# Performance work log

Hardware: AMD Instinct MI355X
Metric: run time of the kernel (lower is better)

Reference implementation:

```python
import math
import jax, jax.numpy as jnp
from jax import lax
import numpy as np

D_MODEL = 1024
BATCH = 32
SEQ = 256
DEPTH = 2
DEC_BATCH = 4
DEC_SEQ = 4096

GRID_W = 64
CHUNK = 64
SUB = 16
EPS = 1e-6
D_FF = 2816
N_DIR = 2
N_BRANCH = 3
M_HEADS = 4
M_DK = 64
M_DV = 128
G_HEADS = 4
G_DK = 64
G_DV = 128
G_RANK = 16
G_TEMP = 16.0
H_HEADS = 4
H_DE = 64
H_DV = 128
MIX_W = 512

IN_SIZES = (
    M_HEADS * M_DK, M_HEADS * M_DK, M_HEADS * M_DV, M_HEADS * M_DV, N_DIR * 2 * M_HEADS,
    G_HEADS * G_DK, G_HEADS * G_DK, G_HEADS * G_DV, G_HEADS * G_DV, N_DIR * G_RANK,
    H_HEADS * H_DE, N_DIR * H_HEADS * H_DE, H_HEADS * H_DV, H_HEADS * H_DV,
    N_BRANCH * D_MODEL,
)
IN_COLS = sum(IN_SIZES)


def rmsnorm(x, w):
    x32 = x.astype(jnp.float32)
    y = x32 * lax.rsqrt(jnp.mean(x32 * x32, axis=-1, keepdims=True) + EPS)
    return y.astype(x.dtype) * w


def head_rmsnorm(x, w, n_heads):
    b, t, wd = x.shape
    xh = x.reshape(b, t, n_heads, wd // n_heads).astype(jnp.float32)
    xh = xh * lax.rsqrt(jnp.mean(xh * xh, axis=-1, keepdims=True) + EPS)
    return xh.reshape(b, t, wd) * w.astype(jnp.float32)


def to_heads(x, n_heads):
    b, t, _ = x.shape
    return x.reshape(b, t, n_heads, -1).transpose(0, 2, 1, 3)


def from_heads(x):
    b, h, t, d = x.shape
    return x.transpose(0, 2, 1, 3).reshape(b, t, h * d)


def dir_stack(fwd, bwd):
    return jnp.concatenate([fwd, jnp.flip(bwd, axis=2)], axis=1)


def dir_merge(o, n_heads):
    return o[:, :n_heads] + jnp.flip(o[:, n_heads:], axis=2)


def to_chunks(x):
    b, h, t = x.shape[:3]
    x = x.reshape(b, h, t // CHUNK, CHUNK, *x.shape[3:])
    return jnp.moveaxis(x, 2, 0)


def from_chunks(y):
    y = jnp.moveaxis(y, 0, 2)
    b, h, n, l = y.shape[:4]
    return y.reshape(b, h, n * l, *y.shape[4:])


def gated_linear_scan(q, k, v, log_a, s0):
    nb = CHUNK // SUB
    tri = jnp.tril(jnp.ones((SUB, SUB), bool))
    blk_lower = jnp.tril(jnp.ones((nb, nb), bool), -1)

    def step(s, inp):
        qc, kc, vc, la = inp
        b, h, l, dk = qc.shape
        dv = vc.shape[-1]
        g = jnp.cumsum(la, axis=2)
        o_inter = jnp.einsum('bhld,bhde->bhle', qc * jnp.exp(g), s)
        qs = qc.reshape(b, h, nb, SUB, dk)
        ks = kc.reshape(b, h, nb, SUB, dk)
        gs = g.reshape(b, h, nb, SUB, dk)
        vs = vc.reshape(b, h, nb, SUB, dv)
        g_end = gs[:, :, :, -1]
        q_off = qs[:, :, :, None] * jnp.exp(jnp.minimum(gs[:, :, :, None] - g_end[:, :, None, :, None], 0.0))
        k_off = ks * jnp.exp(g_end[:, :, :, None] - gs)
        a_off = jnp.einsum('bhijtd,bhjsd->bhijts', q_off, k_off) * blk_lower[:, :, None, None]
        o_off = jnp.einsum('bhijts,bhjse->bhite', a_off, vs)
        decay = jnp.exp(jnp.minimum(gs[:, :, :, :, None] - gs[:, :, :, None, :], 0.0))
        a_diag = jnp.einsum('bhntd,bhntsd,bhnsd->bhnts', qs, decay, ks) * tri
        o_diag = jnp.einsum('bhnts,bhnse->bhnte', a_diag, vs)
        o = o_inter + (o_off + o_diag).reshape(b, h, l, dv)
        g_last = g[:, :, -1]
        s_new = jnp.exp(g_last)[..., None] * s + jnp.einsum(
            'bhld,bhle->bhde', kc * jnp.exp(g_last[:, :, None] - g), vc)
        return s_new, o

    s_fin, o = lax.scan(step, s0, (to_chunks(q), to_chunks(k), to_chunks(v), to_chunks(log_a)))
    return from_chunks(o), s_fin


def mlstm_scan(q, k, v, log_i, log_f, c0, n0, m0):
    tri = jnp.tril(jnp.ones((CHUNK, CHUNK), bool))

    def step(carry, inp):
        c, n, m = carry
        qc, kc, vc, lic, lfc = inp
        b = jnp.cumsum(lfc, axis=-1)
        d = jnp.where(tri, b[..., :, None] - b[..., None, :] + lic[..., None, :], -jnp.inf)
        inter = b + m[..., None]
        m_t = jnp.maximum(inter, jnp.max(d, axis=-1))
        w = jnp.exp(d - m_t[..., None])
        sc = jnp.einsum('bhtd,bhsd->bhts', qc, kc) * w
        e_inter = jnp.exp(inter - m_t)
        num = jnp.einsum('bhts,bhse->bhte', sc, vc) + e_inter[..., None] * jnp.einsum('bhtd,bhde->bhte', qc, c)
        den = jnp.sum(sc, axis=-1) + e_inter * jnp.einsum('bhtd,bhd->bht', qc, n)
        h = num / jnp.maximum(jnp.abs(den), jnp.exp(-m_t))[..., None]
        b_last = b[..., -1]
        lw = b_last[..., None] - b + lic
        m_new = jnp.maximum(b_last + m, jnp.max(lw, axis=-1))
        ws = jnp.exp(lw - m_new[..., None])
        dec = jnp.exp(b_last + m - m_new)
        c_new = dec[..., None, None] * c + jnp.einsum('bhs,bhsd,bhse->bhde', ws, kc, vc)
        n_new = dec[..., None] * n + jnp.einsum('bhs,bhsd->bhd', ws, kc)
        return (c_new, n_new, m_new), h

    (c1, n1, m1), h = lax.scan(step, (c0, n0, m0), (to_chunks(q), to_chunks(k), to_chunks(v),
                                                  to_chunks(log_i), to_chunks(log_f)))
    return from_chunks(h), (c1, n1, m1)


def swiglu(h, w_in, w_out):
    gate, up = jnp.split(jnp.einsum('btd,df->btf', h, w_in), 2, axis=-1)
    return jnp.einsum('btf,fd->btd', jax.nn.silu(gate) * up, w_out)


def grid_position(n_tokens):
    rows = n_tokens // GRID_W
    quarter = D_MODEL // 4
    freqs = jnp.exp(-math.log(10000.0) * jnp.arange(quarter, dtype=jnp.float32) / quarter)
    r = jnp.arange(rows, dtype=jnp.float32)[:, None] * freqs
    cl = jnp.arange(GRID_W, dtype=jnp.float32)[:, None] * freqs
    r_emb = jnp.concatenate([jnp.sin(r), jnp.cos(r)], axis=-1)
    c_emb = jnp.concatenate([jnp.sin(cl), jnp.cos(cl)], axis=-1)
    emb = jnp.concatenate([jnp.broadcast_to(r_emb[:, None], (rows, GRID_W, D_MODEL // 2)),
                           jnp.broadcast_to(c_emb[None], (rows, GRID_W, D_MODEL // 2))], axis=-1)
    return emb.reshape(rows * GRID_W, D_MODEL)


def mixer(h, st, w_in, gate_bias_m, gla_w_up, gla_b, lb, head_norm, w_branch, w_out):
    f32 = jnp.float32
    b, t, _ = h.shape
    proj = jnp.einsum('btd,dc->btc', h, w_in).astype(f32)
    split_at = [int(s) for s in np.cumsum(IN_SIZES)[:-1]]
    (mq, mk, mv, mo, mif, gq, gk, gv, gr, glr, hq, hf, hv, hg, mg) = jnp.split(proj, split_at, axis=-1)
    c0, n0, m0, sg0, sh0 = [s.astype(f32) for s in st]

    q = to_heads(mq, M_HEADS) * (M_DK ** -0.5)
    k = to_heads(mk, M_HEADS)
    v = to_heads(mv, M_HEADS)
    gates = mif.reshape(b, t, N_DIR, 2, M_HEADS) + gate_bias_m.astype(f32)
    log_i = gates[:, :, :, 0].transpose(0, 2, 3, 1)
    log_f = jax.nn.log_sigmoid(gates[:, :, :, 1]).transpose(0, 2, 3, 1)
    h_m, (c1, n1, m1) = mlstm_scan(dir_stack(q, q), dir_stack(k, k), dir_stack(v, v),
                                   dir_stack(log_i[:, 0], log_i[:, 1]), dir_stack(log_f[:, 0], log_f[:, 1]),
                                   c0, n0, m0)
    y_m = jax.nn.sigmoid(mo) * head_rmsnorm(from_heads(dir_merge(h_m, M_HEADS)), head_norm[0], M_HEADS)

    q = to_heads(gq, G_HEADS) * (G_DK ** -0.5)
    k = to_heads(gk, G_HEADS)
    v = to_heads(gv, G_HEADS)
    la = jax.nn.log_sigmoid(jnp.einsum('btzr,zrc->btzc', glr.reshape(b, t, N_DIR, G_RANK), gla_w_up.astype(f32))
                            + gla_b.astype(f32)) / G_TEMP
    o_g, sg1 = gated_linear_scan(dir_stack(q, q), dir_stack(k, k), dir_stack(v, v),
                                 dir_stack(to_heads(la[:, :, 0], G_HEADS), to_heads(la[:, :, 1], G_HEADS)), sg0)
    y_g = jax.nn.silu(gr) * head_rmsnorm(from_heads(dir_merge(o_g, G_HEADS)), head_norm[1], G_HEADS)

    z = hf.reshape(b, t, N_DIR, H_HEADS * H_DE)
    lb = lb.astype(f32)
    log_fh = jnp.log(lb + (1.0 - lb) * jax.nn.sigmoid(z))
    key_h = (1.0 - lb) * jax.nn.sigmoid(-z)
    q = to_heads(hq, H_HEADS)
    i_v = to_heads(jax.nn.silu(hv), H_HEADS)
    o_h, sh1 = gated_linear_scan(dir_stack(q, q),
                                 dir_stack(to_heads(key_h[:, :, 0], H_HEADS), to_heads(key_h[:, :, 1], H_HEADS)),
                                 dir_stack(i_v, i_v),
                                 dir_stack(to_heads(log_fh[:, :, 0], H_HEADS), to_heads(log_fh[:, :, 1], H_HEADS)),
                                 sh0)
    y_h = jax.nn.silu(hg) * head_rmsnorm(from_heads(dir_merge(o_h, H_HEADS)), head_norm[2], H_HEADS)

    ys = jnp.stack([y_m, y_g, y_h], axis=2).astype(h.dtype)
    branch = jnp.einsum('btnc,ncd->btnd', ys, w_branch)
    merge_gate = jax.nn.sigmoid(mg).reshape(b, t, N_BRANCH, D_MODEL).astype(h.dtype)
    out = jnp.einsum('btd,de->bte', jnp.sum(merge_gate * branch, axis=2), w_out)
    return out.astype(h.dtype), (c1, n1, m1, sg1, sh1)


def trunk_layer(x, mod, pos, st, norm_pre, norm_post, w_ffn_in, w_ffn_out, w_in, gate_bias_m,
                gla_w_up, gla_b, lb, head_norm, w_branch, w_out):
    md = [mod[:, :, i] for i in range(9)]

    def modulate(x_, i, j):
        return rmsnorm(x_, norm_pre[j]) * (1.0 + md[i + 1]) + md[i]

    h = modulate(x, 0, 0)
    x = x + 0.5 * md[2] * rmsnorm(swiglu(h, w_ffn_in[0], w_ffn_out[0]), norm_post[0])
    h = modulate(x, 3, 1)
    if pos is not None:
        h = h + pos
    y, st = mixer(h, st, w_in, gate_bias_m, gla_w_up, gla_b, lb, head_norm, w_branch, w_out)
    x = x + md[5] * rmsnorm(y, norm_post[1])
    h = modulate(x, 6, 2)
    x = x + 0.5 * md[8] * rmsnorm(swiglu(h, w_ffn_in[1], w_ffn_out[1]), norm_post[2])
    return x, st


def setup_inputs(seed: int = 0) -> dict:
    key = jax.random.key(seed)
    ks = jax.random.split(key, 23)

    def nrm(k, shape, s):
        return jax.random.normal(k, shape, jnp.float32) * s

    gb = nrm(ks[16], (DEPTH, N_DIR, 2, M_HEADS), 1.0)
    mlstm_gate_bias = gb * jnp.array([0.1, 0.5], jnp.float32)[:, None] + jnp.array([0.0, 3.0], jnp.float32)[:, None]
    return {
        "x_prompt": nrm(ks[0], (BATCH, SEQ, D_MODEL), 1.0),
        "x_sample": nrm(ks[1], (DEC_BATCH, DEC_SEQ, D_MODEL), 1.0),
        "c": nrm(ks[2], (DEC_BATCH, D_MODEL), 1.0),
# ... rest of the reference not shown
```

## Files before the change

kernel.hip:

```cpp
#include <hip/hip_runtime.h>
#include <hip/hip_cooperative_groups.h>
#include <cstdio>
#include <cstdint>
namespace cg = cooperative_groups;

namespace pg8 {
#define PG8_LAS __attribute__((address_space(3)))
typedef unsigned short bf16_t;
typedef short bf16x8 __attribute__((ext_vector_type(8)));
typedef float f32x4 __attribute__((ext_vector_type(4)));
typedef unsigned u32x4 __attribute__((ext_vector_type(4)));
typedef unsigned u32x2 __attribute__((ext_vector_type(2)));
constexpr int BM = 256, BK = 64, HALF = 128, HTB = HALF * BK * 2, STAGE_BYTES = 8 * HTB, NXCD = 8, WGM = 8;

__host__ __device__ __forceinline__ int lds_byte(int r, int c) { const int st = (r >> 4) * 2 + (c >> 5), rr = r & 15, cc = c & 31, ob = rr * 64 + cc * 2; return st * 1024 + (ob ^ (((ob >> 9) & 1) << 5)); }
__host__ __device__ __forceinline__ void stage_rc(int b, int& R, int& C) { const int st = b / 1024, sb = b % 1024, swz = sb ^ (((sb >> 9) & 1) << 5); R = (st >> 1) * 16 + swz / 64; C = (st & 1) * 32 + (swz % 64) / 2; }
__host__ __device__ __forceinline__ int perm32(int rho) { const int n = rho >> 4, i = rho & 15; return 8 * (i >> 2) + 4 * n + (i & 3); }

struct Unit { int pm, pn; };
template <int M_, int N_, int K_, int LDA_, int LDB_> struct GemmT { const bf16_t* A; const bf16_t* Bt; static constexpr int M = M_, N = N_, K = K_, lda = LDA_, ldb = LDB_; };

template <int M_, int N_, int ADIV, int AMUL, int KS = 1> struct StaticOrderT {
    static constexpr int nM = M_ / BM, nN = N_ / BM, nwg = nM * nN;
    int G, c;
// ... 452 lines not shown
        for (int i = 0; i < 8; ++i) { const bf16_t* pr = P + (size_t)item_row(I, 8 * sg + i) * PN;
            const float z = bf2f(pr[C_HF + I.dir * 256 + ch]); const float sg_ = sigmoidf_(z);
            la[i] = (lb == 0.f) ? logsigf_(z) : __logf(lb + (1.0f - lb) * sg_);
            if (NEEDQ) qv[i] = bf2f(pr[C_HQ + ch]) * 1.0f;
            kv[i] = (1.0f - lb) * (1.0f - sg_); }
    }
}
template <bool NEEDQ>
__device__ __forceinline__ void load_mlstm(const Args& a, const bf16_t* P, const ItemInfo& I, int l, int d, int sg, float (&qv)[8], float (&kv)[8], float (&lf)[8], float (&li)[8]) {
    const float bi = inp(a, I_GB)[((l * 2 + I.dir) * 2 + 0) * 4 + I.head], bf_ = inp(a, I_GB)[((l * 2 + I.dir) * 2 + 1) * 4 + I.head];
#pragma unroll
    for (int i = 0; i < 8; ++i) { const bf16_t* pr = P + (size_t)item_row(I, 8 * sg + i) * PN;
        li[i] = bf2f(pr[C_MIF + I.dir * 8 + I.head]) + bi; lf[i] = logsigf_(bf2f(pr[C_MIF + I.dir * 8 + 4 + I.head]) + bf_);
        if (NEEDQ) qv[i] = bf2f(pr[C_MQ + I.head * 64 + d]) * 0.125f; kv[i] = bf2f(pr[C_MK + I.head * 64 + d]); }
}
__device__ __forceinline__ void stage_vT(const bf16_t* P, const ItemInfo& I, LAS bf16_t* Y, int pitch, int tid) {
    const int s = tid >> 3, eg = tid & 7; const int vb = I.br == 0 ? C_MV : (I.br == 1 ? C_GV : C_HV);
    const bf16_t* pv = P + (size_t)item_row(I, s) * PN + vb + I.head * 128 + 16 * eg;
    const u32x4 v0 = *(const u32x4*)pv, v1 = *(const u32x4*)(pv + 8);
    const unsigned wds[8] = {v0.x, v0.y, v0.z, v0.w, v1.x, v1.y, v1.z, v1.w};
#pragma unroll
    for (int i = 0; i < 8; ++i) { float x0 = bflo(wds[i]), x1 = bfhi(wds[i]); if (I.br == 2) { x0 = siluf_(x0); x1 = siluf_(x1); }
        Y[(16 * eg + 2 * i) * pitch + s] = (bf16_t)f2bf(x0); Y[(16 * eg + 2 * i + 1) * pitch + s] = (bf16_t)f2bf(x1); }
}
__device__ __forceinline__ bf16x8 ldfrag(const LAS bf16_t* T, int pitch, int row0, int k0, int lane) { return *(const LAS bf16x8*)(T + (row0 + (lane & 15)) * pitch + k0 + 8 * (lane >> 4)); }

__device__ __forceinline__ void scan_s1(const Args& a, LAS unsigned char* lds, int l, int g, int it) {
    int tid_ = threadIdx.x; asm volatile("" : "+v"(tid_)); const int tid = tid_, d = tid & 63, lane = d, sg = __builtin_amdgcn_readfirstlane(tid >> 6);
    const ItemInfo I = item_info(g, it);
    const bf16_t* P = (const bf16_t*)(a.ws + WS_BIG);
    bf16_t* US = (bf16_t*)(a.ws + WS_BIG + BIG_US) + (size_t)it * 8192;
    float* DEC = (float*)(a.ws + WS_DEC) + (size_t)it * 64; float* SC = (float*)(a.ws + WS_SC) + (size_t)it * 4;
    LAS bf16_t* XT = (LAS bf16_t*)lds;
    LAS bf16_t* YV = (LAS bf16_t*)(lds + 9216);
    LAS float* TOT = (LAS float*)(lds + 9216 + 20736);
    LAS float* TMX = TOT + 512;
    float qv[8], kv[8], x0[8], x1[8];
    if (I.br == 0) {
        load_mlstm<false>(a, P, I, l, d, sg, qv, kv, x0, x1);
        float run = 0.f;
#pragma unroll
        for (int i = 0; i < 8; ++i) { run += x0[i]; x0[i] = run; }
        TOT[sg * 64 + d] = run; LDS_WAIT(); __syncthreads();
        float pre = 0.f, tot = 0.f;
#pragma unroll
        for (int w = 0; w < 8; ++w) { const float t = TOT[w * 64 + d]; if (w < sg) pre += t; tot += t; }
        float mx = -3.0e38f;
#pragma unroll
        for (int i = 0; i < 8; ++i) { x0[i] = tot - (pre + x0[i]) + x1[i]; mx = fmaxf(mx, x0[i]); }
        TMX[sg * 64 + d] = mx; LDS_WAIT(); __syncthreads();
        float mlw = -3.0e38f;
#pragma unroll
        for (int w = 0; w < 8; ++w) mlw = fmaxf(mlw, TMX[w * 64 + d]);
#pragma unroll
        for (int i = 0; i < 8; ++i) kv[i] *= __expf(x0[i] - mlw);
        if (tid == 0) { SC[0] = mlw; SC[1] = tot; }
        for (int idx = tid; idx < 16 * 64; idx += 512) YV[(128 + (idx >> 6)) * 72 + (idx & 63)] = (bf16_t)((idx >> 6) == 0 ? 0x3F80 : 0);
    } else {
        load_gated<false>(a, P, I, l, d, sg, qv, kv, x0);
        float run = 0.f;
#pragma unroll
        for (int i = 0; i < 8; ++i) { run += x0[i]; x0[i] = run; }
        TOT[sg * 64 + d] = run; LDS_WAIT(); __syncthreads();
        float pre = 0.f, tot = 0.f;
#pragma unroll
        for (int w = 0; w < 8; ++w) { const float t = TOT[w * 64 + d]; if (w < sg) pre += t; tot += t; }
#pragma unroll
        for (int i = 0; i < 8; ++i) kv[i] *= __expf(tot - (pre + x0[i]));
        if (sg == 0) DEC[d] = __expf(tot);
    }
    { u32x4 w; w.x = pk2(kv[0], kv[1]); w.y = pk2(kv[2], kv[3]); w.z = pk2(kv[4], kv[5]); w.w = pk2(kv[6], kv[7]); *(LAS u32x4*)(XT + d * 72 + 8 * sg) = w; }
    stage_vT(P, I, YV, 72, tid);
    LDS_WAIT(); __syncthreads();
    f32x4 acc[4];
#pragma unroll
    for (int mt = 0; mt < 4; ++mt) acc[mt] = (f32x4){0.f, 0.f, 0.f, 0.f};
#pragma unroll
    for (int ks = 0; ks < 2; ++ks) { const bf16x8 b = ldfrag(YV, 72, 16 * sg, 32 * ks, lane);
#pragma unroll
        for (int mt = 0; mt < 4; ++mt) acc[mt] = __builtin_amdgcn_mfma_f32_16x16x32_bf16(ldfrag(XT, 72, 16 * mt, 32 * ks, lane), b, acc[mt], 0, 0, 0); }
    { const int e = 16 * sg + (lane & 15);
#pragma unroll
      for (int mt = 0; mt < 4; ++mt) { u32x2 o; o.x = pk2(acc[mt][0], acc[mt][1]); o.y = pk2(acc[mt][2], acc[mt][3]); *(u32x2*)(US + e * 64 + 16 * mt + 4 * (lane >> 4)) = o; } }
    if (I.br == 0 && sg < 4) {
        f32x4 an = (f32x4){0.f, 0.f, 0.f, 0.f};
#pragma unroll
        for (int ks = 0; ks < 2; ++ks) an = __builtin_amdgcn_mfma_f32_16x16x32_bf16(ldfrag(XT, 72, 16 * sg, 32 * ks, lane), ldfrag(YV, 72, 128, 32 * ks, lane), an, 0, 0, 0);
        if ((lane & 15) == 0) { const int d0 = 16 * sg + 4 * (lane >> 4); DEC[d0] = an[0]; DEC[d0 + 1] = an[1]; DEC[d0 + 2] = an[2]; DEC[d0 + 3] = an[3]; }
    }
    __syncthreads();
}

__device__ __forceinline__ void scan_s2(const Args& a, int l, int g) {
    const int T = g < 2 ? 4096 : 256, NC = T >> 6, nseq = g < 2 ? 2 : 32, nslot = nseq * 24 * 1024;
    bf16_t* USb = (bf16_t*)(a.ws + WS_BIG + BIG_US); float* DECb = (float*)(a.ws + WS_DEC); float* SCb = (float*)(a.ws + WS_SC);
    int tid_ = threadIdx.x; asm volatile("" : "+v"(tid_));
    for (int slot = blockIdx.x * 512 + tid_; slot < nslot; slot += gridDim.x * 512) {
        const int sub = slot & 1023, stream = slot >> 10, hdb = stream % 24, seq = stream / 24, br = hdb >> 3, dir = (hdb >> 2) & 1, head = hdb & 3;
        const int e = sub >> 3, d0 = (sub & 7) * 8;
        float S[8], nst[8], mst = 0.f;
#pragma unroll
        for (int i = 0; i < 8; ++i) { S[i] = 0.f; nst[i] = 0.f; }
        if (g < 2) { const int b = g * 2 + seq; const size_t sidx = (size_t)((b * 2 + l) * 2 + dir) * 4 + head;
            const float* sp = (br == 0 ? inp(a, I_SC) : (br == 1 ? inp(a, I_SG) : inp(a, I_SH))) + sidx * 8192;
#pragma unroll
            for (int i = 0; i < 8; ++i) S[i] = sp[(d0 + i) * 128 + e];
            if (br == 0) { mst = inp(a, I_SM)[sidx];
#pragma unroll
                for (int i = 0; i < 8; ++i) nst[i] = inp(a, I_SN)[sidx * 64 + d0 + i]; } }
        const bool nrow = (br == 0) && (e == 0);
        for (int c0 = 0; c0 < NC; c0 += 4) {
            u32x4 ub[4]; f32x4 q0[4], q1[4]; float m0[4], m1[4];
#pragma unroll
            for (int j = 0; j < 4; ++j) { const size_t it = (size_t)(seq * NC + c0 + j) * 24 + hdb;
                ub[j] = *(const u32x4*)(USb + it * 8192 + e * 64 + d0);
                if (br == 0) { m0[j] = SCb[it * 4]; m1[j] = SCb[it * 4 + 1]; }
                if (br != 0 || nrow) { q0[j] = *(const f32x4*)(DECb + it * 64 + d0); q1[j] = *(const f32x4*)(DECb + it * 64 + d0 + 4); } }
#pragma unroll
            for (int j = 0; j < 4; ++j) { const size_t it = (size_t)(seq * NC + c0 + j) * 24 + hdb;
                bf16_t* p = USb + it * 8192 + e * 64 + d0; float* dec = DECb + it * 64 + d0; float* sc = SCb + it * 4;
                const u32x4 u = ub[j];
                const float uu[8] = {bflo(u.x), bfhi(u.x), bflo(u.y), bfhi(u.y), bflo(u.z), bfhi(u.z), bflo(u.w), bfhi(u.w)};
                { u32x4 w; w.x = pk2(S[0], S[1]); w.y = pk2(S[2], S[3]); w.z = pk2(S[4], S[5]); w.w = pk2(S[6], S[7]); *(u32x4*)p = w; }
                if (br == 0) {
                    const float mlw = m0[j], bl = m1[j]; const float mn = fmaxf(bl + mst, mlw); const float fa = __expf(bl + mst - mn), fb = __expf(mlw - mn);
                    if (nrow) { const f32x4 n0 = q0[j], n1 = q1[j];
                        *(f32x4*)dec = (f32x4){nst[0], nst[1], nst[2], nst[3]}; *(f32x4*)(dec + 4) = (f32x4){nst[4], nst[5], nst[6], nst[7]};
                        const float nn[8] = {n0.x, n0.y, n0.z, n0.w, n1.x, n1.y, n1.z, n1.w};
#pragma unroll
                        for (int i = 0; i < 8; ++i) nst[i] = fa * nst[i] + fb * nn[i];
                        if (d0 == 0) sc[2] = mst; }
#pragma unroll
                    for (int i = 0; i < 8; ++i) S[i] = fa * S[i] + fb * uu[i];
                    mst = mn;
                } else {
                    const f32x4 a0 = q0[j], a1 = q1[j]; const float dd[8] = {a0.x, a0.y, a0.z, a0.w, a1.x, a1.y, a1.z, a1.w};
#pragma unroll
                    for (int i = 0; i < 8; ++i) S[i] = dd[i] * S[i] + uu[i];
                }
            }
        }
        if (g == 2) { const size_t sidx = (size_t)((seq * 2 + l) * 2 + dir) * 4 + head;
            float* op = a.out + (br == 0 ? OFF_C : (br == 1 ? OFF_G : OFF_H)) + sidx * 8192;
#pragma unroll
            for (int i = 0; i < 8; ++i) op[(d0 + i) * 128 + e] = S[i];
            if (nrow) {
#pragma unroll
                for (int i = 0; i < 8; ++i) a.out[OFF_N + sidx * 64 + d0 + i] = nst[i];
                if (d0 == 0) a.out[OFF_M + sidx] = mst; } }
    }
}

constexpr int S3_QO = 0, S3_KO = 23040, S3_G = 41472, S3_XA = 57856, S3_YV = 75264, S3_TOT = 114432, S3_VEC = 116480;
__device__ __forceinline__ void scan_s3(const Args& a, LAS unsigned char* lds, int l, int g, int it) {
    int tid_ = threadIdx.x; asm volatile("" : "+v"(tid_)); const int tid = tid_, d = tid & 63, lane = d, sg = __builtin_amdgcn_readfirstlane(tid >> 6);
    const ItemInfo I = item_info(g, it);
    const bf16_t* P = (const bf16_t*)(a.ws + WS_BIG);
    const bf16_t* US = (const bf16_t*)(a.ws + WS_BIG + BIG_US) + (size_t)it * 8192;
    const float* DEC = (const float*)(a.ws + WS_DEC) + (size_t)it * 64; const float* SC = (const float*)(a.ws + WS_SC) + (size_t)it * 4;
    bf16_t* Od = I.dir == 0 ? (bf16_t*)(a.ws + WS_A) + (size_t)g * GROWS * 1536 : (bf16_t*)(a.ws + WS_BIG + BIG_OB);
    LAS bf16_t* QO = (LAS bf16_t*)(lds + S3_QO); LAS bf16_t* KO = (LAS bf16_t*)(lds + S3_KO); LAS float* G = (LAS float*)(lds + S3_G);
    LAS bf16_t* XA = (LAS bf16_t*)(lds + S3_XA); LAS bf16_t* YV = (LAS bf16_t*)(lds + S3_YV); LAS float* TOT = (LAS float*)(lds + S3_TOT);
    LAS float* Bv = (LAS float*)(lds + S3_VEC); LAS float* LIv = Bv + 64; LAS float* MT = Bv + 128; LAS float* EI = Bv + 192;
    float qv[8], kv[8], x0[8], x1[8];
    stage_vT(P, I, YV, 136, tid);
    { const int e = tid >> 2, part = tid & 3; const u32x4 s0 = *(const u32x4*)(US + e * 64 + 16 * part), s1 = *(const u32x4*)(US + e * 64 + 16 * part + 8);
      *(LAS u32x4*)(YV + e * 136 + 64 + 16 * part) = s0; *(LAS u32x4*)(YV + e * 136 + 64 + 16 * part + 8) = s1; }
    const int bi = sg >> 1;
    f32x4 acc[4];
#pragma unroll
    for (int nt = 0; nt < 4; ++nt) acc[nt] = (f32x4){0.f, 0.f, 0.f, 0.f};
    if (I.br != 0) {
        load_gated<true>(a, P, I, l, d, sg, qv, kv, x0);
        float run = 0.f;
#pragma unroll
        for (int i = 0; i < 8; ++i) { run += x0[i]; x0[i] = run; }
        TOT[sg * 64 + d] = run; LDS_WAIT(); __syncthreads();
        float pre = 0.f;
#pragma unroll
        for (int w = 0; w < 8; ++w) { const float t = TOT[w * 64 + d]; if (w < sg) pre += t; }
#pragma unroll
        for (int i = 0; i < 8; ++i) { x0[i] += pre; const int s = 8 * sg + i; G[s * 64 + d] = x0[i]; XA[s * 136 + 64 + d] = (bf16_t)f2bf(qv[i] * __expf(x0[i])); }
        LDS_WAIT(); __syncthreads();
        const float gs = bi ? G[(16 * bi - 1) * 64 + d] : 0.f, geo = G[(16 * bi + 15) * 64 + d];
        float gej[3];
#pragma unroll
        for (int j = 0; j < 3; ++j) gej[j] = G[(16 * j + 15) * 64 + d];
#pragma unroll
        for (int i = 0; i < 8; ++i) { const int tt = 8 * (sg & 1) + i;
            QO[(6 + bi) * 1152 + tt * 72 + d] = (bf16_t)f2bf(qv[i] * __expf(x0[i] - gs));
            KO[(4 + bi) * 1152 + tt * 72 + d] = (bf16_t)f2bf(kv[i] * __expf(fminf(gs - x0[i], 80.f)));
            KO[bi * 1152 + tt * 72 + d] = (bf16_t)f2bf(kv[i] * __expf(geo - x0[i]));
#pragma unroll
            for (int j = 0; j < 3; ++j) if (j < bi) QO[(bi * (bi - 1) / 2 + j) * 1152 + tt * 72 + d] = (bf16_t)f2bf(qv[i] * __expf(fminf(x0[i] - gej[j], 0.f))); }
        LDS_WAIT(); __syncthreads();
#pragma unroll
        for (int jj = 0; jj < 2; ++jj) { const int j = 2 * (sg & 1) + jj; f32x4 t = (f32x4){0.f, 0.f, 0.f, 0.f};
            if (j <= bi) { const int qt = (j == bi) ? 6 + bi : bi * (bi - 1) / 2 + j, kt = (j == bi) ? 4 + bi : j;
#pragma unroll
                for (int ks = 0; ks < 2; ++ks) t = __builtin_amdgcn_mfma_f32_16x16x32_bf16(ldfrag(QO + qt * 1152, 72, 0, 32 * ks, lane), ldfrag(KO + kt * 1152, 72, 0, 32 * ks, lane), t, 0, 0, 0); }
#pragma unroll
            for (int r = 0; r < 4; ++r) { const int tl = 4 * (lane >> 4) + r, sl = lane & 15; float v = t[r]; if (j == bi && sl > tl) v = 0.f;
                XA[(16 * bi + tl) * 136 + 16 * j + sl] = (bf16_t)f2bf(v); } }
        LDS_WAIT(); __syncthreads();
    } else {
        load_mlstm<true>(a, P, I, l, d, sg, qv, kv, x0, x1);
        float run = 0.f;
#pragma unroll
        for (int i = 0; i < 8; ++i) { run += x0[i]; x0[i] = run; }
        TOT[sg * 64 + d] = run;
        for (int idx = tid; idx < 16 * 128; idx += 512) { const int r = idx >> 7, k = idx & 127; YV[(128 + r) * 136 + k] = (bf16_t)(r == 0 ? (k < 64 ? 0x3F80u : f2bf(DEC[k - 64])) : 0u); }
        LDS_WAIT(); __syncthreads();
        float pre = 0.f;
#pragma unroll
        for (int w = 0; w < 8; ++w) { const float t = TOT[w * 64 + d]; if (w < sg) pre += t; }
#pragma unroll
        for (int i = 0; i < 8; ++i) { x0[i] += pre; const int s = 8 * sg + i; if (d == 0) { Bv[s] = x0[i]; LIv[s] = x1[i]; }
            QO[s * 72 + d] = (bf16_t)f2bf(qv[i]); KO[s * 72 + d] = (bf16_t)f2bf(kv[i]); }
        LDS_WAIT(); __syncthreads();
        if (tid < 64) { float rn = -3.0e38f; for (int s = 0; s <= tid; ++s) rn = fmaxf(rn, LIv[s] - Bv[s]);
            const float bt = Bv[tid], inter = bt + SC[2], mt = fmaxf(inter, bt + rn); MT[tid] = mt; EI[tid] = __expf(inter - mt); }
        f32x4 t2[2];
#pragma unroll
        for (int jj = 0; jj < 2; ++jj) { const int j = 2 * (sg & 1) + jj; t2[jj] = (f32x4){0.f, 0.f, 0.f, 0.f};
            if (j <= bi) {
#pragma unroll
                for (int ks = 0; ks < 2; ++ks) t2[jj] = __builtin_amdgcn_mfma_f32_16x16x32_bf16(ldfrag(QO, 72, 16 * bi, 32 * ks, lane), ldfrag(KO, 72, 16 * j, 32 * ks, lane), t2[jj], 0, 0, 0); } }
        LDS_WAIT(); __syncthreads();
#pragma unroll
        for (int jj = 0; jj < 2; ++jj) { const int j = 2 * (sg & 1) + jj;
#pragma unroll
            for (int r = 0; r < 4; ++r) { const int t = 16 * bi + 4 * (lane >> 4) + r, s = 16 * j + (lane & 15); float v = 0.f;
                if (s <= t) v = t2[jj][r] * __expf(Bv[t] - Bv[s] + LIv[s] - MT[t]);
                XA[t * 136 + s] = (bf16_t)f2bf(v); } }
#pragma unroll
        for (int i = 0; i < 8; ++i) { const int s = 8 * sg + i; XA[s * 136 + 64 + d] = (bf16_t)f2bf(qv[i] * EI[s]); }
        LDS_WAIT(); __syncthreads();
    }
    f32x4 accd[4];
#pragma unroll
    for (int nt = 0; nt < 4; ++nt) accd[nt] = (f32x4){0.f, 0.f, 0.f, 0.f};
#pragma unroll
    for (int ks = 0; ks < 4; ++ks) { const bf16x8 av = ldfrag(YV, 136, 16 * sg, 32 * ks, lane);
        bf16x8 ad = av; if (I.br == 0) ad = ldfrag(YV, 136, 128, 32 * ks, lane);
#pragma unroll
        for (int nt = 0; nt < 4; ++nt) { const bf16x8 bx = ldfrag(XA, 136, 16 * nt, 32 * ks, lane);
            acc[nt] = __builtin_amdgcn_mfma_f32_16x16x32_bf16(av, bx, acc[nt], 0, 0, 0);
            if (I.br == 0) accd[nt] = __builtin_amdgcn_mfma_f32_16x16x32_bf16(ad, bx, accd[nt], 0, 0, 0); } }
    const int ecol = I.br * 512 + I.head * 128 + 16 * sg + 4 * (lane >> 4);
#pragma unroll
    for (int nt = 0; nt < 4; ++nt) { const int t = 16 * nt + (lane & 15); f32x4 o = acc[nt];
        if (I.br == 0) { const float den = __shfl(accd[nt][0], lane & 15); const float dn = fmaxf(fabsf(den), __expf(-MT[t])); o = o * (1.0f / dn); }
        u32x2 w; w.x = pk2(o[0], o[1]); w.y = pk2(o[2], o[3]);
        *(u32x2*)(Od + (size_t)item_row(I, t) * 1536 + ecol) = w; }
    __syncthreads();
}

__device__ __forceinline__ void headnorm_row(const Args& a, int l, int g, int lr, int lane) {
    const bf16_t* P = (const bf16_t*)(a.ws + WS_BIG) + (size_t)lr * PN;
    bf16_t* of = (bf16_t*)(a.ws + WS_A) + ((size_t)g * GROWS + lr) * 1536; const bf16_t* ob = (const bf16_t*)(a.ws + WS_BIG + BIG_OB) + (size_t)lr * 1536;
#pragma unroll
    for (int br = 0; br < 3; ++br) { const int c = br * 512 + 8 * lane;
        const u32x4 f = *(const u32x4*)(of + c), b = *(const u32x4*)(ob + c);
        float o[8] = {bflo(f.x) + bflo(b.x), bfhi(f.x) + bfhi(b.x), bflo(f.y) + bflo(b.y), bfhi(f.y) + bfhi(b.y), bflo(f.z) + bflo(b.z), bfhi(f.z) + bfhi(b.z), bflo(f.w) + bflo(b.w), bfhi(f.w) + bfhi(b.w)};
        float ss = 0.f;
#pragma unroll
        for (int i = 0; i < 8; ++i) ss += o[i] * o[i];
        ss += __shfl_xor(ss, 1); ss += __shfl_xor(ss, 2); ss += __shfl_xor(ss, 4); ss += __shfl_xor(ss, 8);
        const float rr = rsqrtf(ss * (1.0f / 128.0f) + EPSN);
        const u32x4 gt = *(const u32x4*)(P + (br == 0 ? C_MO : (br == 1 ? C_GR : C_HG)) + 8 * lane);
        const float gv[8] = {bflo(gt.x), bfhi(gt.x), bflo(gt.y), bfhi(gt.y), bflo(gt.z), bfhi(gt.z), bflo(gt.w), bfhi(gt.w)};
        const float* hn = inp(a, I_HN) + (size_t)(l * 3 + br) * 512 + 8 * lane;
        const f32x4 h0 = *(const f32x4*)hn, h1 = *(const f32x4*)(hn + 4); const float hw[8] = {h0.x, h0.y, h0.z, h0.w, h1.x, h1.y, h1.z, h1.w};
        float y[8];
#pragma unroll
        for (int i = 0; i < 8; ++i) { const float gg = br == 0 ? sigmoidf_(gv[i]) : siluf_(gv[i]); y[i] = gg * (o[i] * rr) * hw[i]; }
        u32x4 w; w.x = pk2(y[0], y[1]); w.y = pk2(y[2], y[3]); w.z = pk2(y[4], y[5]); w.w = pk2(y[6], y[7]); *(u32x4*)(of + c) = w; }
}

#ifndef REP_S1
#define REP_S1 1
#endif
#ifndef REP_S3
#define REP_S3 1
#endif
#ifndef REP_G
#define REP_G 1
#endif
template <int M_, int N_, int K_, int LDA_, int LDB_, int ADIV, int AMUL, int KS, class Epi>
__device__ __forceinline__ void run_gemm(LAS unsigned char* lds, const bf16_t* A, const bf16_t* Bt, const Epi& E) {
    typedef pg8::GemmT<M_, N_, K_, LDA_, LDB_> GT; GT g{A, Bt}; typedef pg8::StaticOrderT<M_, N_, ADIV, AMUL, KS> SO; SO S; S.init((int)gridDim.x, (int)blockIdx.x);
    pg8::gemm_phase<GT, Epi, SO, true, true>((PG8_LAS unsigned char*)lds, g, S, E);
}

__global__ void __launch_bounds__(512, 2) mk_fwd(Args a) {
    extern __shared__ __attribute__((aligned(16))) unsigned char lds_raw[];
    LAS unsigned char* lds = (LAS unsigned char*)lds_raw;
    cg::grid_group grid = cg::this_grid();
    for (int u = threadIdx.x; u < (LDS_BYTES - 131072) / 4; u += 512) ((LAS unsigned*)(lds + 131072))[u] = 0u;
    __syncthreads();
    (void)xcd_barrier_post((unsigned*)a.ws, (volatile LAS unsigned*)(lds + 131072 + 352));
    const int tid = threadIdx.x, lane = tid & 63, wave = __builtin_amdgcn_readfirstlane(tid >> 6);
    const int G = gridDim.x, gw = blockIdx.x * 8 + wave, NGW = G * 8;
    unsigned char* ws = a.ws;
    float* mod = (float*)(ws + WS_MOD);

#ifndef SKIP_PRO
    convert_weights(a, lds, 0, gw, NGW, lane, wave);
    ada_partial(a, gw, NGW, lane);
    { float* pos = (float*)(ws + WS_POS);
      for (int i = blockIdx.x * 512 + tid; i < 64 * 512; i += G * 512) { const int v = i >> 9, j = i & 511, fi = j & 255;
          const float fr = expf((-9.210340371976184f * (float)fi) / 256.0f); const float ang = (float)v * fr; pos[i] = j < 256 ? sinf(ang) : cosf(ang); } }
    grid.sync();
    { const float* modp = (const float*)(ws + WS_MODP);
      for (int i = blockIdx.x * 512 + tid; i < 2 * 5 * 9216; i += G * 512) { const int col = i % 9216, l = i / (5 * 9216); float s = inp(a, I_BADA)[l * 9216 + col];
#pragma unroll
          for (int ks = 0; ks < 8; ++ks) s += modp[(size_t)ks * (2 * 5 * 9216) + i]; mod[i] = s; } }
    xcd_barrier_ni((unsigned*)a.ws, 131072 + 352);
    { RowOp op{}; op.src_input = 1; op.has_y = 0; op.has_xn = 1; op.npre = inp(a, I_NPRE); op.md_base = mod; op.si = 0; op.add_pos = 0;
      rowwise_all(a, op, gw, NGW, lane); }
    xcd_barrier_ni((unsigned*)a.ws, 131072 + 352);
#endif

    for (int l = 0; l < 2; ++l) {
        for (int st = 0; st < 25; ++st) {
            int tid = threadIdx.x; asm volatile("" : "+v"(tid));
            const int lane = tid & 63, wave = __builtin_amdgcn_readfirstlane(tid >> 6), gw = blockIdx.x * 8 + wave;
            unsigned char* ws = a.ws; asm volatile("" : "+s"(ws));
            float* mod = (float*)(ws + WS_MOD); const float* modl = mod + (size_t)l * 5 * 9216;
            bf16_t* XN = (bf16_t*)(ws + WS_XN); bf16_t* BIG = (bf16_t*)(ws + WS_BIG); float* Y = (float*)(ws + WS_A); bf16_t* YS = (bf16_t*)(ws + WS_A);
            unsigned char* wb = ws + WS_W; const int G = gridDim.x, NGW = G * 8;
            const int kind = (st == 0 || st == 22) ? 0 : (st == 1 || st == 20 || st == 23) ? 1 : (st == 2 || st == 21 || st == 24) ? 2 : (st == 18) ? 3 : (st == 19) ? 4 : 5 + ((st - 3) % 5);
            const int g = (st >= 3 && st < 18) ? (st - 3) / 5 : 0;
            switch (kind) {
            case 0: {
#ifndef SKIP_G0
                const int f = st == 0 ? 0 : 1; EpiSwiGLU E{BIG, DFF};
                for (int rep = 0; rep < REP_G; ++rep) run_gemm<MTOT, NFF2, D, D, D, 0, 0, 1>(lds, XN, (const bf16_t*)(wb + W_FFIN) + (size_t)f * NFF2 * D, E);
#endif
                break; }
            case 1: {
#ifndef SKIP_G1
                EpiBf16 E{(bf16_t*)Y, D, 4, (size_t)MTOT * D};
                for (int rep = 0; rep < REP_G; ++rep)
                if (st == 20) run_gemm<MTOT, 2 * D, 1536, 3072, 3072, 4, 1536, 2>(lds, BIG, (const bf16_t*)(wb + W_O3), E);
                else run_gemm<MTOT, 2 * D, DFF / 2, DFF, DFF, 4, DFF / 2, 2>(lds, BIG, (const bf16_t*)(wb + W_FFOUT) + (size_t)(st == 1 ? 0 : 1) * D * DFF, E);
#endif
                break; }
            case 2: {
#ifndef SKIP_ROW
                RowOp op{}; op.has_y = 1; op.mdg_base = modl + (st == 2 ? 2 : st == 21 ? 5 : 8) * D; op.coef = st == 21 ? 1.0f : 0.5f;
                op.npost = inp(a, I_NPOST) + (size_t)(l * 3 + (st == 2 ? 0 : st == 21 ? 1 : 2)) * D; op.src_input = (l == 0 && st == 2) ? 1 : 0;
                if (st == 2) { op.has_xn = 1; op.npre = inp(a, I_NPRE) + (size_t)(l * 3 + 1) * D; op.md_base = modl; op.si = 3; op.add_pos = 1; }
                else if (st == 21) { op.has_xn = 1; op.npre = inp(a, I_NPRE) + (size_t)(l * 3 + 2) * D; op.md_base = modl; op.si = 6; op.add_pos = 0; }
                else { op.has_xn = (l == 0) ? 1 : 0; op.npre = inp(a, I_NPRE) + (size_t)3 * D; op.md_base = mod + (size_t)5 * 9216; op.si = 0; op.add_pos = 0; }
                rowwise_all(a, op, gw, NGW, lane);
                if (st == 24 && l == 0) { __syncthreads(); convert_weights(a, lds, 1, gw, NGW, lane, wave); }
#endif
                break; }
            case 3: {
#ifndef SKIP_G3
                EpiBf16 E{BIG, 3072, 0, 0};
                for (int rep = 0; rep < REP_G; ++rep) run_gemm<MTOT, 3072, 512, 1536, 512, 4, 512, 1>(lds, YS, (const bf16_t*)(wb + W_B), E);
#endif
                break; }
            case 4: {
#ifndef SKIP_G4
                EpiGateMul E{BIG, 3072};
                run_gemm<MTOT, MGN, D, D, D, 0, 0, 1>(lds, XN, (const bf16_t*)(wb + W_MG), E);
#endif
                break; }
            case 5: {
#ifndef SKIP_G3
                EpiBf16 E{BIG, PN, 0, 0};
                for (int rep = 0; rep < REP_G; ++rep) run_gemm<GROWS, PN, D, D, D, 0, 0, 1>(lds, XN + (size_t)g * GROWS * D, (const bf16_t*)(wb + W_P), E);
#endif
                break; }
            case 6: {
#ifndef SKIP_S1
                for (int rep = 0; rep < REP_S1; ++rep) for (int it = blockIdx.x; it < 3072; it += G) scan_s1(a, lds, l, g, it);
#endif
                break; }
            case 7: {
#ifndef SKIP_S2
                scan_s2(a, l, g);
#endif
                break; }
            case 8: {
#ifndef SKIP_S3
                for (int rep = 0; rep < REP_S3; ++rep) for (int it = blockIdx.x; it < 3072; it += G) scan_s3(a, lds, l, g, it);
#endif
                break; }
            default: {
#ifndef SKIP_HN
                for (int lr = gw; lr < GROWS; lr += NGW) headnorm_row(a, l, g, lr, lane);
#endif
                break; }
            }
            xcd_barrier_ni((unsigned*)a.ws, 131072 + 352);
#ifdef EXTRA_SYNC
            xcd_barrier_ni((unsigned*)a.ws, 131072 + 352);
#endif
        }
    }
}

extern "C" void kernel_launch(void* const* d_in, const int* in_sizes, int n_in, void* d_out, int out_size, void* d_ws, size_t ws_size, hipStream_t stream) {
    static int grid = 0;
    if (grid == 0) {
        if (n_in != 23 || ws_size < WS_END) { fprintf(stderr, "kernel_launch: unexpected n_in %d / ws_size %zu (need %zu)\n", n_in, ws_size, (size_t)WS_END); grid = -1; return; }
        int dev = 0, cus = 0, per_cu = 0;
        hipGetDevice(&dev); hipDeviceGetAttribute(&cus, hipDeviceAttributeMultiprocessorCount, dev);
        hipFuncSetAttribute((const void*)mk_fwd, hipFuncAttributeMaxDynamicSharedMemorySize, LDS_BYTES);
        hipOccupancyMaxActiveBlocksPerMultiprocessor(&per_cu, (const void*)mk_fwd, 512, LDS_BYTES);
        (void)hipGetLastError();
        if (per_cu < 1) per_cu = 1;
        grid = cus;
    }
    if (grid < 0) return;
    if (hipMemsetAsync(d_ws, 0, 16384, stream) != hipSuccess) { fprintf(stderr, "memset failed\n"); return; }
    Args a{};
    for (int i = 0; i < 23; ++i) a.in[i] = (const float*)d_in[i];
    a.out = (float*)d_out; a.ws = (unsigned char*)d_ws;
    void* args[] = {&a};
    hipError_t e = hipLaunchCooperativeKernel((const void*)mk_fwd, dim3(grid), dim3(512), args, LDS_BYTES, stream);
    if (e != hipSuccess) fprintf(stderr, "cooperative launch failed: %s (grid %d)\n", hipGetErrorString(e), grid);
}
```

Before: 5.530 ms.

## Fuse bidirectional scan outputs and head RMSNorm into scan stage three

```diff
diff --git a/kernel.hip b/kernel.hip
--- a/kernel.hip
+++ b/kernel.hip
@@ -628,18 +628,24 @@
 }
 
 constexpr int S3_QO = 0, S3_KO = 23040, S3_G = 41472, S3_XA = 57856, S3_YV = 75264, S3_TOT = 114432, S3_VEC = 116480;
-__device__ __forceinline__ void scan_s3(const Args& a, LAS unsigned char* lds, int l, int g, int it) {
+__device__ __forceinline__ void scan_s3(const Args& a, LAS unsigned char* lds, int l, int g, int it2) {
     int tid_ = threadIdx.x; asm volatile("" : "+v"(tid_)); const int tid = tid_, d = tid & 63, lane = d, sg = __builtin_amdgcn_readfirstlane(tid >> 6);
-    const ItemInfo I = item_info(g, it);
+    const int hb = it2 % 12, cgl = it2 / 12; ItemInfo I; I.br = hb >> 2; I.head = hb & 3; I.T = g < 2 ? 4096 : 256; I.NC = I.T >> 6; I.seq = cgl / I.NC; const int cn = cgl % I.NC; I.dir = 0; I.c = cn;
     const bf16_t* P = (const bf16_t*)(a.ws + WS_BIG);
-    const bf16_t* US = (const bf16_t*)(a.ws + WS_BIG + BIG_US) + (size_t)it * 8192;
-    const float* DEC = (const float*)(a.ws + WS_DEC) + (size_t)it * 64; const float* SC = (const float*)(a.ws + WS_SC) + (size_t)it * 4;
-    bf16_t* Od = I.dir == 0 ? (bf16_t*)(a.ws + WS_A) + (size_t)g * GROWS * 1536 : (bf16_t*)(a.ws + WS_BIG + BIG_OB);
     LAS bf16_t* QO = (LAS bf16_t*)(lds + S3_QO); LAS bf16_t* KO = (LAS bf16_t*)(lds + S3_KO); LAS float* G = (LAS float*)(lds + S3_G);
     LAS bf16_t* XA = (LAS bf16_t*)(lds + S3_XA); LAS bf16_t* YV = (LAS bf16_t*)(lds + S3_YV); LAS float* TOT = (LAS float*)(lds + S3_TOT);
     LAS float* Bv = (LAS float*)(lds + S3_VEC); LAS float* LIv = Bv + 64; LAS float* MT = Bv + 128; LAS float* EI = Bv + 192;
+    stage_vT(P, I, YV, 136, tid);
+    f32x4 osum[4];
+#pragma unroll
+    for (int nt = 0; nt < 4; ++nt) osum[nt] = (f32x4){0.f, 0.f, 0.f, 0.f};
+  for (int dir = 0; dir < 2; ++dir) {
+    I.dir = dir; I.c = dir ? I.NC - 1 - cn : cn;
+    const int it = (I.seq * I.NC + I.c) * 24 + I.br * 8 + dir * 4 + I.head;
+#define RV(x) (dir ? 63 - (x) : (x))
+    const bf16_t* US = (const bf16_t*)(a.ws + WS_BIG + BIG_US) + (size_t)it * 8192;
+    const float* DEC = (const float*)(a.ws + WS_DEC) + (size_t)it * 64; const float* SC = (const float*)(a.ws + WS_SC) + (size_t)it * 4;
     float qv[8], kv[8], x0[8], x1[8];
-    stage_vT(P, I, YV, 136, tid);
     { const int e = tid >> 2, part = tid & 3; const u32x4 s0 = *(const u32x4*)(US + e * 64 + 16 * part), s1 = *(const u32x4*)(US + e * 64 + 16 * part + 8);
       *(LAS u32x4*)(YV + e * 136 + 64 + 16 * part) = s0; *(LAS u32x4*)(YV + e * 136 + 64 + 16 * part + 8) = s1; }
     const int bi = sg >> 1;
@@ -656,7 +662,7 @@
 #pragma unroll
         for (int w = 0; w < 8; ++w) { const float t = TOT[w * 64 + d]; if (w < sg) pre += t; }
 #pragma unroll
-        for (int i = 0; i < 8; ++i) { x0[i] += pre; const int s = 8 * sg + i; G[s * 64 + d] = x0[i]; XA[s * 136 + 64 + d] = (bf16_t)f2bf(qv[i] * __expf(x0[i])); }
+        for (int i = 0; i < 8; ++i) { x0[i] += pre; const int s = 8 * sg + i; G[s * 64 + d] = x0[i]; XA[RV(s) * 136 + 64 + d] = (bf16_t)f2bf(qv[i] * __expf(x0[i])); }
         LDS_WAIT(); __syncthreads();
         const float gs = bi ? G[(16 * bi - 1) * 64 + d] : 0.f, geo = G[(16 * bi + 15) * 64 + d];
         float gej[3];
@@ -677,7 +683,7 @@
                 for (int ks = 0; ks < 2; ++ks) t = __builtin_amdgcn_mfma_f32_16x16x32_bf16(ldfrag(QO + qt * 1152, 72, 0, 32 * ks, lane), ldfrag(KO + kt * 1152, 72, 0, 32 * ks, lane), t, 0, 0, 0); }
 #pragma unroll
             for (int r = 0; r < 4; ++r) { const int tl = 4 * (lane >> 4) + r, sl = lane & 15; float v = t[r]; if (j == bi && sl > tl) v = 0.f;
-                XA[(16 * bi + tl) * 136 + 16 * j + sl] = (bf16_t)f2bf(v); } }
+                XA[RV(16 * bi + tl) * 136 + RV(16 * j + sl)] = (bf16_t)f2bf(v); } }
         LDS_WAIT(); __syncthreads();
     } else {
         load_mlstm<true>(a, P, I, l, d, sg, qv, kv, x0, x1);
@@ -695,7 +701,7 @@
             QO[s * 72 + d] = (bf16_t)f2bf(qv[i]); KO[s * 72 + d] = (bf16_t)f2bf(kv[i]); }
         LDS_WAIT(); __syncthreads();
         if (tid < 64) { float rn = -3.0e38f; for (int s = 0; s <= tid; ++s) rn = fmaxf(rn, LIv[s] - Bv[s]);
-            const float bt = Bv[tid], inter = bt + SC[2], mt = fmaxf(inter, bt + rn); MT[tid] = mt; EI[tid] = __expf(inter - mt); }
+            const float bt = Bv[tid], inter = bt + SC[2], mt = fmaxf(inter, bt + rn); MT[RV(tid)] = mt; EI[RV(tid)] = __expf(inter - mt); }
         f32x4 t2[2];
 #pragma unroll
         for (int jj = 0; jj < 2; ++jj) { const int j = 2 * (sg & 1) + jj; t2[jj] = (f32x4){0.f, 0.f, 0.f, 0.f};
@@ -707,10 +713,10 @@
         for (int jj = 0; jj < 2; ++jj) { const int j = 2 * (sg & 1) + jj;
 #pragma unroll
             for (int r = 0; r < 4; ++r) { const int t = 16 * bi + 4 * (lane >> 4) + r, s = 16 * j + (lane & 15); float v = 0.f;
-                if (s <= t) v = t2[jj][r] * __expf(Bv[t] - Bv[s] + LIv[s] - MT[t]);
-                XA[t * 136 + s] = (bf16_t)f2bf(v); } }
-#pragma unroll
-        for (int i = 0; i < 8; ++i) { const int s = 8 * sg + i; XA[s * 136 + 64 + d] = (bf16_t)f2bf(qv[i] * EI[s]); }
+                if (s <= t) v = t2[jj][r] * __expf(Bv[t] - Bv[s] + LIv[s] - MT[RV(t)]);
+                XA[RV(t) * 136 + RV(s)] = (bf16_t)f2bf(v); } }
+#pragma unroll
+        for (int i = 0; i < 8; ++i) { const int s = 8 * sg + i; XA[RV(s) * 136 + 64 + d] = (bf16_t)f2bf(qv[i] * EI[RV(s)]); }
         LDS_WAIT(); __syncthreads();
     }
     f32x4 accd[4];
@@ -723,37 +729,39 @@
         for (int nt = 0; nt < 4; ++nt) { const bf16x8 bx = ldfrag(XA, 136, 16 * nt, 32 * ks, lane);
             acc[nt] = __builtin_amdgcn_mfma_f32_16x16x32_bf16(av, bx, acc[nt], 0, 0, 0);
             if (I.br == 0) accd[nt] = __builtin_amdgcn_mfma_f32_16x16x32_bf16(ad, bx, accd[nt], 0, 0, 0); } }
-    const int ecol = I.br * 512 + I.head * 128 + 16 * sg + 4 * (lane >> 4);
 #pragma unroll
     for (int nt = 0; nt < 4; ++nt) { const int t = 16 * nt + (lane & 15); f32x4 o = acc[nt];
         if (I.br == 0) { const float den = __shfl(accd[nt][0], lane & 15); const float dn = fmaxf(fabsf(den), __expf(-MT[t])); o = o * (1.0f / dn); }
-        u32x2 w; w.x = pk2(o[0], o[1]); w.y = pk2(o[2], o[3]);
-        *(u32x2*)(Od + (size_t)item_row(I, t) * 1536 + ecol) = w; }
+        osum[nt] = osum[nt] + o; }
     __syncthreads();
-}
-
-__device__ __forceinline__ void headnorm_row(const Args& a, int l, int g, int lr, int lane) {
-    const bf16_t* P = (const bf16_t*)(a.ws + WS_BIG) + (size_t)lr * PN;
-    bf16_t* of = (bf16_t*)(a.ws + WS_A) + ((size_t)g * GROWS + lr) * 1536; const bf16_t* ob = (const bf16_t*)(a.ws + WS_BIG + BIG_OB) + (size_t)lr * 1536;
-#pragma unroll
-    for (int br = 0; br < 3; ++br) { const int c = br * 512 + 8 * lane;
-        const u32x4 f = *(const u32x4*)(of + c), b = *(const u32x4*)(ob + c);
-        float o[8] = {bflo(f.x) + bflo(b.x), bfhi(f.x) + bfhi(b.x), bflo(f.y) + bflo(b.y), bfhi(f.y) + bfhi(b.y), bflo(f.z) + bflo(b.z), bfhi(f.z) + bfhi(b.z), bflo(f.w) + bflo(b.w), bfhi(f.w) + bfhi(b.w)};
-        float ss = 0.f;
-#pragma unroll
-        for (int i = 0; i < 8; ++i) ss += o[i] * o[i];
-        ss += __shfl_xor(ss, 1); ss += __shfl_xor(ss, 2); ss += __shfl_xor(ss, 4); ss += __shfl_xor(ss, 8);
-        const float rr = rsqrtf(ss * (1.0f / 128.0f) + EPSN);
-        const u32x4 gt = *(const u32x4*)(P + (br == 0 ? C_MO : (br == 1 ? C_GR : C_HG)) + 8 * lane);
-        const float gv[8] = {bflo(gt.x), bfhi(gt.x), bflo(gt.y), bfhi(gt.y), bflo(gt.z), bfhi(gt.z), bflo(gt.w), bfhi(gt.w)};
-        const float* hn = inp(a, I_HN) + (size_t)(l * 3 + br) * 512 + 8 * lane;
-        const f32x4 h0 = *(const f32x4*)hn, h1 = *(const f32x4*)(hn + 4); const float hw[8] = {h0.x, h0.y, h0.z, h0.w, h1.x, h1.y, h1.z, h1.w};
-        float y[8];
-#pragma unroll
-        for (int i = 0; i < 8; ++i) { const float gg = br == 0 ? sigmoidf_(gv[i]) : siluf_(gv[i]); y[i] = gg * (o[i] * rr) * hw[i]; }
-        u32x4 w; w.x = pk2(y[0], y[1]); w.y = pk2(y[2], y[3]); w.z = pk2(y[4], y[5]); w.w = pk2(y[6], y[7]); *(u32x4*)(of + c) = w; }
-}
-
+#undef RV
+  }
+    LAS float* RED = TOT;
+#pragma unroll
+    for (int nt = 0; nt < 4; ++nt) { float ss = (osum[nt][0] * osum[nt][0] + osum[nt][1] * osum[nt][1]) + (osum[nt][2] * osum[nt][2] + osum[nt][3] * osum[nt][3]);
+        ss += __shfl_xor(ss, 16); ss += __shfl_xor(ss, 32);
+        if (lane < 16) RED[sg * 64 + 16 * nt + lane] = ss; }
+    LDS_WAIT(); __syncthreads();
+    const int e0 = 16 * sg + 4 * (lane >> 4); const int gcol = (I.br == 0 ? C_MO : (I.br == 1 ? C_GR : C_HG)) + I.head * 128 + e0;
+    const f32x4 hw = *(const f32x4*)(inp(a, I_HN) + (size_t)(l * 3 + I.br) * 512 + I.head * 128 + e0);
+    bf16_t* YSo = (bf16_t*)(a.ws + WS_A) + (size_t)g * GROWS * 1536;
+#pragma unroll
+    for (int nt = 0; nt < 4; ++nt) { const int t = 16 * nt + (lane & 15); float tot = 0.f;
+#pragma unroll
+        for (int w = 0; w < 8; ++w) tot += RED[w * 64 + t];
+        const float rr = rsqrtf(tot * (1.0f / 128.0f) + EPSN);
+        const int lr = I.seq * I.T + 64 * cn + t;
+        const u32x2 gt = *(const u32x2*)(P + (size_t)lr * PN + gcol);
+        const float gv[4] = {bflo(gt.x), bfhi(gt.x), bflo(gt.y), bfhi(gt.y)}; float y[4];
+#pragma unroll
+        for (int r = 0; r < 4; ++r) { const float gg = I.br == 0 ? sigmoidf_(gv[r]) : siluf_(gv[r]); y[r] = gg * (osum[nt][r] * rr) * hw[r]; }
+        u32x2 w; w.x = pk2(y[0], y[1]); w.y = pk2(y[2], y[3]);
+        *(u32x2*)(YSo + (size_t)lr * 1536 + I.br * 512 + I.head * 128 + e0) = w; }
+    __syncthreads();
+}
+
+
+enum { ST_F1IN = 0, ST_F1OUT = 1, ST_ROWA = 2, ST_G0 = 3, ST_BR = 15, ST_MG = 16, ST_OUT = 17, ST_ROWB = 18, ST_F2IN = 19, ST_F2OUT = 20, ST_ROWC = 21, NST = 22 };
 #ifndef REP_S1
 #define REP_S1 1
 #endif
@@ -799,19 +807,19 @@
 #endif
 
     for (int l = 0; l < 2; ++l) {
-        for (int st = 0; st < 25; ++st) {
+        for (int st = 0; st < NST; ++st) {
             int tid = threadIdx.x; asm volatile("" : "+v"(tid));
             const int lane = tid & 63, wave = __builtin_amdgcn_readfirstlane(tid >> 6), gw = blockIdx.x * 8 + wave;
             unsigned char* ws = a.ws; asm volatile("" : "+s"(ws));
             float* mod = (float*)(ws + WS_MOD); const float* modl = mod + (size_t)l * 5 * 9216;
             bf16_t* XN = (bf16_t*)(ws + WS_XN); bf16_t* BIG = (bf16_t*)(ws + WS_BIG); float* Y = (float*)(ws + WS_A); bf16_t* YS = (bf16_t*)(ws + WS_A);
             unsigned char* wb = ws + WS_W; const int G = gridDim.x, NGW = G * 8;
-            const int kind = (st == 0 || st == 22) ? 0 : (st == 1 || st == 20 || st == 23) ? 1 : (st == 2 || st == 21 || st == 24) ? 2 : (st == 18) ? 3 : (st == 19) ? 4 : 5 + ((st - 3) % 5);
-            const int g = (st >= 3 && st < 18) ? (st - 3) / 5 : 0;
+            const int kind = (st == ST_F1IN || st == ST_F2IN) ? 0 : (st == ST_F1OUT || st == ST_OUT || st == ST_F2OUT) ? 1 : (st == ST_ROWA || st == ST_ROWB || st == ST_ROWC) ? 2 : (st == ST_BR) ? 3 : (st == ST_MG) ? 4 : 5 + ((st - ST_G0) % 4);
+            const int g = (st >= ST_G0 && st < ST_BR) ? (st - ST_G0) / 4 : 0;
             switch (kind) {
             case 0: {
 #ifndef SKIP_G0
-                const int f = st == 0 ? 0 : 1; EpiSwiGLU E{BIG, DFF};
+                const int f = st == ST_F1IN ? 0 : 1; EpiSwiGLU E{BIG, DFF};
                 for (int rep = 0; rep < REP_G; ++rep) run_gemm<MTOT, NFF2, D, D, D, 0, 0, 1>(lds, XN, (const bf16_t*)(wb + W_FFIN) + (size_t)f * NFF2 * D, E);
 #endif
                 break; }
@@ -819,19 +827,19 @@
 #ifndef SKIP_G1
                 EpiBf16 E{(bf16_t*)Y, D, 4, (size_t)MTOT * D};
                 for (int rep = 0; rep < REP_G; ++rep)
-                if (st == 20) run_gemm<MTOT, 2 * D, 1536, 3072, 3072, 4, 1536, 2>(lds, BIG, (const bf16_t*)(wb + W_O3), E);
-                else run_gemm<MTOT, 2 * D, DFF / 2, DFF, DFF, 4, DFF / 2, 2>(lds, BIG, (const bf16_t*)(wb + W_FFOUT) + (size_t)(st == 1 ? 0 : 1) * D * DFF, E);
+                if (st == ST_OUT) run_gemm<MTOT, 2 * D, 1536, 3072, 3072, 4, 1536, 2>(lds, BIG, (const bf16_t*)(wb + W_O3), E);
+                else run_gemm<MTOT, 2 * D, DFF / 2, DFF, DFF, 4, DFF / 2, 2>(lds, BIG, (const bf16_t*)(wb + W_FFOUT) + (size_t)(st == ST_F1OUT ? 0 : 1) * D * DFF, E);
 #endif
                 break; }
             case 2: {
 #ifndef SKIP_ROW
-                RowOp op{}; op.has_y = 1; op.mdg_base = modl + (st == 2 ? 2 : st == 21 ? 5 : 8) * D; op.coef = st == 21 ? 1.0f : 0.5f;
-                op.npost = inp(a, I_NPOST) + (size_t)(l * 3 + (st == 2 ? 0 : st == 21 ? 1 : 2)) * D; op.src_input = (l == 0 && st == 2) ? 1 : 0;
-                if (st == 2) { op.has_xn = 1; op.npre = inp(a, I_NPRE) + (size_t)(l * 3 + 1) * D; op.md_base = modl; op.si = 3; op.add_pos = 1; }
-                else if (st == 21) { op.has_xn = 1; op.npre = inp(a, I_NPRE) + (size_t)(l * 3 + 2) * D; op.md_base = modl; op.si = 6; op.add_pos = 0; }
+                RowOp op{}; op.has_y = 1; op.mdg_base = modl + (st == ST_ROWA ? 2 : st == ST_ROWB ? 5 : 8) * D; op.coef = st == ST_ROWB ? 1.0f : 0.5f;
+                op.npost = inp(a, I_NPOST) + (size_t)(l * 3 + (st == ST_ROWA ? 0 : st == ST_ROWB ? 1 : 2)) * D; op.src_input = (l == 0 && st == ST_ROWA) ? 1 : 0;
+                if (st == ST_ROWA) { op.has_xn = 1; op.npre = inp(a, I_NPRE) + (size_t)(l * 3 + 1) * D; op.md_base = modl; op.si = 3; op.add_pos = 1; }
+                else if (st == ST_ROWB) { op.has_xn = 1; op.npre = inp(a, I_NPRE) + (size_t)(l * 3 + 2) * D; op.md_base = modl; op.si = 6; op.add_pos = 0; }
                 else { op.has_xn = (l == 0) ? 1 : 0; op.npre = inp(a, I_NPRE) + (size_t)3 * D; op.md_base = mod + (size_t)5 * 9216; op.si = 0; op.add_pos = 0; }
                 rowwise_all(a, op, gw, NGW, lane);
-                if (st == 24 && l == 0) { __syncthreads(); convert_weights(a, lds, 1, gw, NGW, lane, wave); }
+                if (st == ST_ROWC && l == 0) { __syncthreads(); convert_weights(a, lds, 1, gw, NGW, lane, wave); }
 #endif
                 break; }
             case 3: {
@@ -864,16 +872,12 @@
                 break; }
             case 8: {
 #ifndef SKIP_S3
-                for (int rep = 0; rep < REP_S3; ++rep) for (int it = blockIdx.x; it < 3072; it += G) scan_s3(a, lds, l, g, it);
+                for (int rep = 0; rep < REP_S3; ++rep) for (int it = blockIdx.x; it < 1536; it += G) scan_s3(a, lds, l, g, it);
 #endif
                 break; }
-            default: {
-#ifndef SKIP_HN
-                for (int lr = gw; lr < GROWS; lr += NGW) headnorm_row(a, l, g, lr, lane);
-#endif
-                break; }
+            default: break;
             }
-            xcd_barrier_ni((unsigned*)a.ws, 131072 + 352);
+            if (st != ST_BR) xcd_barrier_ni((unsigned*)a.ws, 131072 + 352); else { asm volatile("s_waitcnt vmcnt(0)" ::: "memory"); __syncthreads(); }
 #ifdef EXTRA_SYNC
             xcd_barrier_ni((unsigned*)a.ws, 131072 + 352);
 #endif
```

After: 5.432 ms. No clear change (-1.8%).
